# Kernel tuning notes

Hardware: AMD Instinct MI355X
Metric: run time of the kernel (lower is better)

## Reference

```python
"""Hybrid decoder trunk: DEPTH layers, each a single adaLN-modulated mixer sub-layer with DeepNorm post-LayerNorm.

Each layer runs three causal token mixers in parallel on the same modulated, normalised input h:
  A) stick-breaking attention (8 heads x 64), strictly causal, no softmax, no positional encoding;
  B) HGRN2 gated linear recurrence with 128x128 state expansion (4 heads), chunkwise form, layer-wise forget-gate lower bound;
  C) short gated depthwise width-3 causal convolution (512 channels).
All branch inputs, per-branch SiLU gate paths and the three per-channel merge gates come from ONE combined input projection.
Each branch is projected to D_MODEL, the three are merged by sigmoid gates, then one output projection.
Residual: x <- LayerNorm(alpha * x + (1 + gate_c) * y), alpha = (2*DEPTH)^(1/4).

Inputs:  x (BATCH, SEQ, D_MODEL), c (BATCH, D_MODEL), per-layer parameters stacked on a leading DEPTH axis.
Output:  (BATCH, SEQ, D_MODEL).
"""
import jax
import jax.numpy as jnp
from jax import lax
import numpy as np

D_MODEL = 1024
BATCH = 8
SEQ = 2048
DEPTH = 2

SB_HEADS = 8
SB_HEAD_DIM = 64
SB_WIDTH = SB_HEADS * SB_HEAD_DIM
SB_BLOCK = 128
HG_HEADS = 4
HG_HEAD_DIM = 128
HG_WIDTH = HG_HEADS * HG_HEAD_DIM
HG_CHUNK = 64
CONV_WIDTH = 512
CONV_K = 3
N_BRANCH = 3
IN_COLS = 4 * SB_WIDTH + 4 * HG_WIDTH + 4 * CONV_WIDTH + N_BRANCH * D_MODEL
LN_EPS = 1e-5
RMS_EPS = 1e-6


def _standardize(x):
    """Parameter-free LayerNorm over the last axis, float32 statistics, returns float32."""
    xf = x.astype(jnp.float32)
    mu = jnp.mean(xf, axis=-1, keepdims=True)
    xc = xf - mu
    var = jnp.mean(xc * xc, axis=-1, keepdims=True)
    return xc * lax.rsqrt(var + LN_EPS)


def _stick_breaking(q, k, v):
    """q, k, v: (B, S, H, dh). Returns (B, S, H, dh) float32.
    A[t,s] = sigmoid(z_ts) * prod_{s<j<t} (1 - sigmoid(z_tj)), s < t, z = q.k / sqrt(dh)."""
    B, S, H, dh = q.shape
    scale = dh ** -0.5
    qf = q.astype(jnp.float32)
    kf = k.astype(jnp.float32)
    vf = v.astype(jnp.float32)
    outs = []
    for blk in range(S // SB_BLOCK):
        t0 = blk * SB_BLOCK
        t1 = t0 + SB_BLOCK
        z = jnp.einsum('bthd,bshd->bhts', qf[:, t0:t1], kf[:, :t1]) * scale
        mask = jnp.arange(t1)[None, :] < (t0 + jnp.arange(SB_BLOCK))[:, None]
        log_1m_beta = jnp.where(mask, -jax.nn.softplus(z), 0.0)
        log_surv = lax.cumsum(log_1m_beta, axis=3, reverse=True) - log_1m_beta
        a = jnp.where(mask, jnp.exp(jax.nn.log_sigmoid(z) + log_surv), 0.0)
        outs.append(jnp.einsum('bhts,bshd->bthd', a, vf[:, :t1]))
    return jnp.concatenate(outs, axis=1)


def _hgrn2(q, f_pre, i_in, lb):
    """q, f_pre: (B,S,H,dk); i_in: (B,S,H,dv); lb: (H,dk) lower bound.
    f = lb + (1-lb) sigmoid(f_pre); S_t = diag(f_t) S_{t-1} + (1-f_t) i_t^T; o_t = S_t^T q_t.
    Chunkwise: exact in-chunk decays, recurrent state carried across chunks. Returns (B,S,H,dv) float32."""
    B, S, H, dk = q.shape
    dv = i_in.shape[-1]
    n_chunks = S // HG_CHUNK
    f = lb + (1.0 - lb) * jax.nn.sigmoid(f_pre.astype(jnp.float32))
    k = 1.0 - f
    g = jnp.log(f)

    def to_chunks(a):
        return a.reshape(B, n_chunks, HG_CHUNK, H, a.shape[-1]).transpose(1, 0, 3, 2, 4)

    qc = to_chunks(q.astype(jnp.float32))
    kc = to_chunks(k)
    vc = to_chunks(i_in.astype(jnp.float32))
    bc = jnp.cumsum(to_chunks(g), axis=3)
    causal = jnp.tril(jnp.ones((HG_CHUNK, HG_CHUNK), dtype=bool))

    def step(state, inp):
        q_c, k_c, v_c, b_c = inp
        inter = jnp.einsum('bhtd,bhde->bhte', q_c * jnp.exp(b_c), state)
        diff = b_c[:, :, :, None, :] - b_c[:, :, None, :, :]
        decay = jnp.exp(jnp.where(causal[:, :, None], diff, -jnp.inf))
        scores = jnp.einsum('bhtsd,bhsd->bhts', q_c[:, :, :, None, :] * decay, k_c)
        intra = jnp.einsum('bhts,bhse->bhte', scores, v_c)
        b_end = b_c[:, :, -1, :]
        k_dec = k_c * jnp.exp(b_end[:, :, None, :] - b_c)
        new_state = jnp.exp(b_end)[..., None] * state + jnp.einsum('bhsd,bhse->bhde', k_dec, v_c)
        return new_state, inter + intra

    state0 = jnp.zeros((B, H, dk, dv), jnp.float32)
    _, o = lax.scan(step, state0, (qc, kc, vc, bc))
    return o.transpose(1, 0, 3, 2, 4).reshape(B, S, H, dv)


def _short_conv(u, w):
    """Causal depthwise conv over positions. u: (B,S,C), w: (K,C). y_t = sum_k w[k] u_{t-K+1+k}."""
    ch = u.shape[-1]
    return lax.conv_general_dilated(
        u, w[:, None, :].astype(u.dtype), window_strides=(1,), padding=[(CONV_K - 1, 0)],
        dimension_numbers=('NWC', 'WIO', 'NWC'), feature_group_count=ch)


def setup_inputs(seed: int = 0) -> dict:
    key = jax.random.key(seed)
    ks = jax.random.split(key, 12)
    beta = (8.0 * DEPTH) ** -0.25

    def nrm(k, shape, scale):
        return jax.random.normal(k, shape, jnp.float32) * scale

    return {
        "x": nrm(ks[0], (BATCH, SEQ, D_MODEL), 1.0),
        "c": nrm(ks[1], (BATCH, D_MODEL), 1.0),
        "w_mod": nrm(ks[2], (DEPTH, D_MODEL, 3 * D_MODEL), 0.2 * D_MODEL ** -0.5),
        "b_mod": nrm(ks[3], (DEPTH, 3 * D_MODEL), 0.01),
        "w_in": nrm(ks[4], (DEPTH, D_MODEL, IN_COLS), D_MODEL ** -0.5),
        "conv_w": nrm(ks[5], (DEPTH, CONV_K, CONV_WIDTH), CONV_K ** -0.5),
        "hgrn_norm_w": 1.0 + nrm(ks[6], (DEPTH, HG_HEAD_DIM), 0.02),
        "lower_bounds": nrm(ks[7], (DEPTH, HG_WIDTH), 0.1),
        "w_branch": nrm(ks[8], (DEPTH, N_BRANCH, SB_WIDTH, D_MODEL), beta * SB_WIDTH ** -0.5),
        "w_out": nrm(ks[9], (DEPTH, D_MODEL, D_MODEL), beta * D_MODEL ** -0.5),
        "ln_g": 1.0 + nrm(ks[10], (DEPTH, D_MODEL), 0.02),
        "ln_b": nrm(ks[11], (DEPTH, D_MODEL), 0.02),
    }


def reference(x, c, w_mod, b_mod, w_in, conv_w, hgrn_norm_w, lower_bounds, w_branch, w_out, ln_g, ln_b):
    B, S, D = x.shape
    dt = x.dtype
    alpha = (2.0 * DEPTH) ** 0.25
    p = jax.nn.softmax(lower_bounds.astype(jnp.float32), axis=0)
    lbs = jnp.cumsum(p, axis=0) - p[0:1]
    sizes = [SB_WIDTH] * 4 + [HG_WIDTH] * 4 + [CONV_WIDTH] * 4 + [D_MODEL] * N_BRANCH
    splits = np.cumsum(sizes[:-1]).tolist()

    for l in range(DEPTH):
        mod = (c @ w_mod[l] + b_mod[l])[:, None, :]
        shift, scale, gate = jnp.split(mod.astype(jnp.float32), 3, axis=-1)
        h = (_standardize(x) * (1.0 + scale) + shift).astype(dt)

        proj = h @ w_in[l]
        (q_a, k_a, v_a, z_a, q_b, f_b, i_b, z_b,
         pre_c, post_c, u_c, z_c, g_a, g_b, g_c) = jnp.split(proj, splits, axis=-1)

        o_a = _stick_breaking(q_a.reshape(B, S, SB_HEADS, SB_HEAD_DIM),
                              k_a.reshape(B, S, SB_HEADS, SB_HEAD_DIM),
                              v_a.reshape(B, S, SB_HEADS, SB_HEAD_DIM)).reshape(B, S, SB_WIDTH)
        y_a = (o_a * jax.nn.silu(z_a.astype(jnp.float32))).astype(dt)

        o_b = _hgrn2(jax.nn.silu(q_b).reshape(B, S, HG_HEADS, HG_HEAD_DIM),
                     f_b.reshape(B, S, HG_HEADS, HG_HEAD_DIM),
                     i_b.reshape(B, S, HG_HEADS, HG_HEAD_DIM),
                     lbs[l].reshape(HG_HEADS, HG_HEAD_DIM))
        o_b = o_b * lax.rsqrt(jnp.mean(o_b * o_b, axis=-1, keepdims=True) + RMS_EPS)
        o_b = (o_b * hgrn_norm_w[l].astype(jnp.float32)).reshape(B, S, HG_WIDTH)
        y_b = (o_b * jax.nn.silu(z_b.astype(jnp.float32))).astype(dt)

        y_c = post_c * _short_conv(pre_c * u_c, conv_w[l]) * jax.nn.silu(z_c)

        merged = (jax.nn.sigmoid(g_a) * (y_a @ w_branch[l, 0])
                  + jax.nn.sigmoid(g_b) * (y_b @ w_branch[l, 1])
                  + jax.nn.sigmoid(g_c) * (y_c.astype(dt) @ w_branch[l, 2]))
        y = (merged @ w_out[l]).astype(jnp.float32)

        r = alpha * x.astype(jnp.float32) + (1.0 + gate) * y
        x = (_standardize(r) * ln_g[l] + ln_b[l]).astype(dt)
    return x
```

## Files before the change

### kernel.hip

```cpp
#include <hip/hip_runtime.h>
#include <hip/hip_cooperative_groups.h>
#include <cstdio>
#include <cstdint>
namespace cg = cooperative_groups;

#define LAS __attribute__((address_space(3)))
typedef unsigned short bf16_t;
typedef short bf16x8 __attribute__((ext_vector_type(8)));
typedef short s16x4 __attribute__((ext_vector_type(4)));
typedef float f32x2 __attribute__((ext_vector_type(2)));
typedef float f32x4 __attribute__((ext_vector_type(4)));
typedef float f32x16 __attribute__((ext_vector_type(16)));
typedef unsigned u32x2 __attribute__((ext_vector_type(2)));
typedef unsigned u32x4 __attribute__((ext_vector_type(4)));

constexpr int D_MODEL = 1024, BATCH = 8, SEQ = 2048, DEPTH = 2, M_TOK = BATCH * SEQ;
constexpr int IN_COLS = 9216, MIX_COLS = 6144;
constexpr int PITCH = 7168;
constexpr size_t PITCHB = (size_t)PITCH * 2;
constexpr int C_QA = 0, C_KA = 512, C_VA = 1024, C_ZA = 1536, C_QB = 2048, C_FB = 2560, C_IB = 3072, C_ZB = 3584, C_PU = 4096  , C_PZ = 4608  , C_ZC = 5632  , C_H = 6144;
constexpr int C_MERGED = 4096;
constexpr float LN_EPS = 1e-5f, RMS_EPS = 1e-6f;
constexpr float LOG2E = 1.4426950408889634f;
constexpr float QSCALE = 0.125f * LOG2E;
// ... 366 lines not shown
    int d0 = n0;
    if (conv_perm && n0 >= 4096 && n0 < 6144) { const int g = (n0 - 4096) >> 9, ch0 = (n0 - 4096) & 511; d0 = 4096 + 256 * ((ch0 >> 7) + ((g & 1) ? 4 : 0)) + 128 * (g >> 1) + (ch0 & 127); }
    const int kr = lane >> 3, n4 = (lane & 7) * 4;
    f32x4 v[8];
#pragma unroll
    for (int i = 0; i < 8; ++i) v[i] = *(const f32x4*)(W + (size_t)(k0 + 8 * i + kr) * N + n0 + n4);
#pragma unroll
    for (int i = 0; i < 8; ++i) { LAS float* d = scr + (8 * i + kr) * 33 + n4; d[0] = v[i].x; d[1] = v[i].y; d[2] = v[i].z; d[3] = v[i].w; }
    asm volatile("s_waitcnt lgkmcnt(0)" ::: "memory");
    const int c = lane & 7;
#pragma unroll
    for (int j = 0; j < 4; ++j) { const int n = (lane >> 3) + 8 * j; const LAS float* s = scr + (8 * c) * 33 + n;
        u32x4 o; o.x = cvt_pk_bf16(s[0 * 33], s[1 * 33]); o.y = cvt_pk_bf16(s[2 * 33], s[3 * 33]); o.z = cvt_pk_bf16(s[4 * 33], s[5 * 33]); o.w = cvt_pk_bf16(s[6 * 33], s[7 * 33]);
        *(u32x4*)(WT + (size_t)(d0 + n) * ldw + k0 + 8 * c) = o; }
    asm volatile("s_waitcnt lgkmcnt(0)" ::: "memory");
}

__device__ __forceinline__ void row_standardize(f32x4 (&v)[4]) {
    float s = 0.f;
#pragma unroll
    for (int j = 0; j < 4; ++j) s += (v[j].x + v[j].y) + (v[j].z + v[j].w);
    const float mean = wave_sum(s) * (1.f / D_MODEL); float s2 = 0.f;
#pragma unroll
    for (int j = 0; j < 4; ++j) { v[j] = v[j] - mean; s2 += (v[j].x * v[j].x + v[j].y * v[j].y) + (v[j].z * v[j].z + v[j].w * v[j].w); }
    const float rstd = __builtin_amdgcn_rsqf(wave_sum(s2) * (1.f / D_MODEL) + LN_EPS);
#pragma unroll
    for (int j = 0; j < 4; ++j) v[j] = v[j] * rstd;
}
__device__ __forceinline__ void write_h_row(const f32x4 (&v)[4], const float* modb, bf16_t* hrow, int lane) {
#pragma unroll
    for (int j = 0; j < 4; ++j) { const int col = 4 * (lane + 64 * j);
        const f32x4 sh = *(const f32x4*)(modb + col), sc = *(const f32x4*)(modb + 1024 + col);
        const f32x4 h = v[j] * (sc + 1.0f) + sh;
        u32x2 w; w.x = cvt_pk_bf16(h.x, h.y); w.y = cvt_pk_bf16(h.z, h.w);
        *(u32x2*)(hrow + col) = w; }
}

typedef short v4i16_t __attribute__((ext_vector_type(4)));
__device__ __forceinline__ s16x4 vtr(const LAS bf16_t* p) { return __builtin_bit_cast(s16x4, __builtin_amdgcn_ds_read_tr16_b64_v4i16((LAS v4i16_t*)p)); }
constexpr float STICK_DEAD = -44.0f;
__device__ __forceinline__ void attn_unit(LAS unsigned char* lds, bf16_t* ACT, int b, int h, int qb) {
    const int tid = fresh_tid(), lane = tid & 63, r32 = lane & 31, hi = lane >> 5;
    const int wid = __builtin_amdgcn_readfirstlane(tid >> 6);
    bf16_t* base = ACT + (size_t)b * SEQ * PITCH;
    const int tq0 = qb * 256 + wid * 32, tq = tq0 + r32;
    LAS bf16_t* Kw = (LAS bf16_t*)(lds + wid * 9728);
    LAS bf16_t* Vw = Kw + 32 * 72;
    LAS float* stg = (LAS float*)(lds + wid * 9728);
    bf16x8 qr[4];
#pragma unroll
    for (int d0 = 0; d0 < 4; ++d0) qr[d0] = *(const bf16x8*)(base + (size_t)tq * PITCH + C_QA + h * 64 + d0 * 16 + hi * 8);
    f32x16 o0, o1;
#pragma unroll
    for (int r = 0; r < 16; ++r) { o0[r] = 0.f; o1[r] = 0.f; }
    float R = 0.f;
    const int srow = lane >> 3, sch = lane & 7;
    const bf16_t* kg = base + (size_t)srow * PITCH + C_KA + h * 64 + sch * 8;
    const bf16_t* vg = base + (size_t)srow * PITCH + C_VA + h * 64 + sch * 8;
    const LAS bf16_t* vb = Vw + (4 * hi + ((lane & 15) >> 2)) * 80 + 16 * ((lane >> 4) & 1) + 4 * (lane & 3);
    u32x4 kreg[4], vreg[4];
    int kb = tq0;
#pragma unroll
    for (int i = 0; i < 4; ++i) { kreg[i] = *(const u32x4*)(kg + (size_t)(kb + 8 * i) * PITCH); vreg[i] = *(const u32x4*)(vg + (size_t)(kb + 8 * i) * PITCH); }
    for (;;) {
#pragma unroll
        for (int i = 0; i < 4; ++i) { *(LAS u32x4*)(Kw + (srow + 8 * i) * 72 + sch * 8) = kreg[i]; *(LAS u32x4*)(Vw + (srow + 8 * i) * 80 + sch * 8) = vreg[i]; }
        const int kbn = kb - 32;
        if (kbn >= 0) {
#pragma unroll
            for (int i = 0; i < 4; ++i) { kreg[i] = *(const u32x4*)(kg + (size_t)(kbn + 8 * i) * PITCH); vreg[i] = *(const u32x4*)(vg + (size_t)(kbn + 8 * i) * PITCH); }
        }
        f32x16 p0;
#pragma unroll
        for (int r = 0; r < 16; ++r) p0[r] = 0.f;
#pragma unroll
        for (int d0 = 0; d0 < 4; ++d0) {
            const bf16x8 a0 = *(const LAS bf16x8*)(Kw + r32 * 72 + d0 * 16 + hi * 8);
            p0 = __builtin_amdgcn_mfma_f32_32x32x16_bf16(a0, qr[d0], p0, 0, 0, 0);
        }
        float x0[16];
        if (kb < tq0) {
#pragma unroll
            for (int r = 0; r < 16; ++r) { const float z = p0[r]; const float sp = fmaxf(z, 0.f) + lg2(1.0f + ex2(-fabsf(z))); x0[r] = sp; p0[r] = z - sp; }
        } else {
            const int kvl = kb + 4 * hi;
#pragma unroll
            for (int r = 0; r < 16; ++r) { const int kv = kvl + (r & 3) + 8 * (r >> 2);
                const float z = p0[r]; const float sp = fmaxf(z, 0.f) + lg2(1.0f + ex2(-fabsf(z))); const bool ok = kv < tq; x0[r] = ok ? sp : 0.f; p0[r] = ok ? z - sp : -INFINITY; }
        }
        float Gs[4], Gh1[4], Tt[4];
#pragma unroll
        for (int g = 0; g < 4; ++g) Gs[g] = (x0[4 * g] + x0[4 * g + 1]) + (x0[4 * g + 2] + x0[4 * g + 3]);
#pragma unroll
        for (int g = 0; g < 4; ++g) { auto rr = __builtin_amdgcn_permlane32_swap(__float_as_uint(Gs[g]), __float_as_uint(Gs[g]), false, false);
            Gh1[g] = __uint_as_float(rr[1]); Tt[g] = __uint_as_float(rr[0]) + __uint_as_float(rr[1]); }
        float run = R;
#pragma unroll
        for (int g = 3; g >= 0; --g) {
            const float off = hi ? run : run - Gh1[g];
            const int q4 = 4 * g;
            const float s3 = off, s2 = s3 - x0[q4 + 3], s1 = s2 - x0[q4 + 2], s0 = s1 - x0[q4 + 1];
            p0[q4 + 3] = ex2(p0[q4 + 3] + s3); p0[q4 + 2] = ex2(p0[q4 + 2] + s2); p0[q4 + 1] = ex2(p0[q4 + 1] + s1); p0[q4] = ex2(p0[q4] + s0);
            run -= Tt[g];
        }
        R = run;
#pragma unroll
        for (int s = 0; s < 2; ++s) {
            u32x4 w; const int r0 = 8 * s;
            w.x = cvt_pk_bf16(p0[r0], p0[r0 + 1]); w.y = cvt_pk_bf16(p0[r0 + 2], p0[r0 + 3]); w.z = cvt_pk_bf16(p0[r0 + 4], p0[r0 + 5]); w.w = cvt_pk_bf16(p0[r0 + 6], p0[r0 + 7]);
            const bf16x8 af = __builtin_bit_cast(bf16x8, w);
            { const s16x4 lo = vtr(vb + (16 * s) * 80), hh = vtr(vb + (16 * s + 8) * 80);
              const bf16x8 bfr = (bf16x8){lo[0], lo[1], lo[2], lo[3], hh[0], hh[1], hh[2], hh[3]};
              o0 = __builtin_amdgcn_mfma_f32_32x32x16_bf16(af, bfr, o0, 0, 0, 0); }
            { const s16x4 lo = vtr(vb + (16 * s) * 80 + 32), hh = vtr(vb + (16 * s + 8) * 80 + 32);
              const bf16x8 bfr = (bf16x8){lo[0], lo[1], lo[2], lo[3], hh[0], hh[1], hh[2], hh[3]};
              o1 = __builtin_amdgcn_mfma_f32_32x32x16_bf16(af, bfr, o1, 0, 0, 0); }
        }
        if (kbn < 0 || !__any(R > STICK_DEAD)) break;
        kb = kbn;
    }
#pragma unroll
    for (int r = 0; r < 16; ++r) { stg[crow(r, hi) * 68 + r32] = o0[r]; stg[crow(r, hi) * 68 + 32 + r32] = o1[r]; }
    asm volatile("s_waitcnt lgkmcnt(0)" ::: "memory");
#pragma unroll
    for (int i = 0; i < 4; ++i) { const int row = i * 8 + (lane >> 3), ch = lane & 7;
        const f32x4 a = *(const LAS f32x4*)(stg + row * 68 + ch * 8), c = *(const LAS f32x4*)(stg + row * 68 + ch * 8 + 4);
        bf16_t* zp = base + (size_t)(tq0 + row) * PITCH + C_ZA + h * 64 + ch * 8;
        const u32x4 z = *(const u32x4*)zp;
        u32x4 w; w.x = cvt_pk_bf16(a.x * bf_lo(z.x), a.y * bf_hi(z.x)); w.y = cvt_pk_bf16(a.z * bf_lo(z.y), a.w * bf_hi(z.y));
        w.z = cvt_pk_bf16(c.x * bf_lo(z.z), c.y * bf_hi(z.z)); w.w = cvt_pk_bf16(c.z * bf_lo(z.w), c.w * bf_hi(z.w));
        *(u32x4*)zp = w; }
    asm volatile("s_waitcnt lgkmcnt(0)" ::: "memory");
}

__device__ __forceinline__ float layer_lb(const float* lower_bounds, int l, int ch) {
    float mx = -INFINITY;
    for (int i = 0; i < DEPTH; ++i) mx = fmaxf(mx, lower_bounds[i * 512 + ch]);
    float den = 0.f, num = 0.f;
    for (int i = 0; i < DEPTH; ++i) { const float e = __expf(lower_bounds[i * 512 + ch] - mx); den += e; if (i >= 1 && i <= l) num += e; }
    return num / den;
}
template <int MODE>
__device__ __forceinline__ void hgrn_pass(LAS unsigned char* lds, bf16_t* ACT, const Params& P, int l, int bh, int c0, int nc) {
    const int tid = fresh_tid(), lane = tid & 63, r32 = lane & 31, hi = lane >> 5;
    const int wid = __builtin_amdgcn_readfirstlane(tid >> 6);
    LAS bf16_t* Q1 = (LAS bf16_t*)(lds);
    LAS bf16_t* Q2 = (LAS bf16_t*)(lds + 17408);
    LAS bf16_t* K2 = (LAS bf16_t*)(lds + 34816);
    LAS float*  OT = (LAS float*)(lds);
    LAS bf16_t* K3T = (LAS bf16_t*)(lds + 52224);
    LAS bf16_t* VT = (LAS bf16_t*)(lds + 70656);
    LAS bf16_t* Pm = (LAS bf16_t*)(lds + 89088);
    LAS bf16_t* ST = (LAS bf16_t*)(lds + 98304);
    LAS float* SCX = (LAS float*)(lds + 133632);
    const int d = tid & 127, part = tid >> 7, b = bh >> 2, h = bh & 3;
    const float lbv = layer_lb(P.lower_bounds, l, h * 128 + d);
    bf16_t* base = ACT + (size_t)b * SEQ * PITCH + h * 128;
    bf16_t* Ug = (bf16_t*)(P.ws + WS_U) + (size_t)bh * 32 * 16384;
    float* Dg = (float*)(P.ws + WS_DEND) + (size_t)bh * 32 * 128;
    const float* nw = P.hgrn_norm_w + l * 128;
    const int tb = wid & 1, eb = wid >> 1;
    bf16_t fin[16], qin[16], vin[16];
#pragma unroll
    for (int i = 0; i < 16; ++i) { const bf16_t* rp = base + (size_t)(c0 * 64 + 16 * part + i) * PITCH + d; fin[i] = rp[C_FB]; vin[i] = rp[C_IB]; if (MODE == 1) qin[i] = rp[C_QB]; }
    for (int ci = 0; ci < nc; ++ci) {
        const int c = c0 + ci;
        u32x4 stp[4];
        if (MODE == 1) {
#pragma unroll
            for (int i = 0; i < 4; ++i) { const int idx = tid + 512 * i; stp[i] = (c > 0) ? *(const u32x4*)(Ug + (size_t)(c - 1) * 16384 + (idx >> 4) * 128 + (idx & 15) * 8) : (u32x4){0u, 0u, 0u, 0u}; }
        }
        float g2[16], kk[16];
        float runb = 0.f;
#pragma unroll
        for (int i = 0; i < 16; ++i) { const float f = lbv + (1.0f - lbv) * sigmoidf_(bf2f(fin[i])); kk[i] = 1.0f - f; runb += lg2(f); g2[i] = runb; }
        SCX[part * 128 + d] = runb;
        __syncthreads();
        const float t0 = SCX[d], t1 = SCX[128 + d], t2 = SCX[256 + d], t3 = SCX[384 + d];
        const float offp = (part > 0 ? t0 : 0.f) + (part > 1 ? t1 : 0.f) + (part > 2 ? t2 : 0.f);
        const float cmid = t0 + t1, bend = (t0 + t1) + (t2 + t3);
        {
            unsigned k3w[8], vw[8];
#pragma unroll
            for (int i = 0; i < 16; i += 2) {
                const float B0 = offp + g2[i], B1 = offp + g2[i + 1];
                if (MODE == 1) {
                    const float q0 = bf2f(qin[i]), q1 = bf2f(qin[i + 1]);
                    const int t = 16 * part + i;
                    Q1[t * 136 + d] = (bf16_t)(cvt_pk_bf16(q0 * ex2(B0), 0.f) & 0xffffu); Q1[(t + 1) * 136 + d] = (bf16_t)(cvt_pk_bf16(q1 * ex2(B1), 0.f) & 0xffffu);
                    Q2[t * 136 + d] = (bf16_t)(cvt_pk_bf16(q0 * ex2(B0 - cmid), 0.f) & 0xffffu); Q2[(t + 1) * 136 + d] = (bf16_t)(cvt_pk_bf16(q1 * ex2(B1 - cmid), 0.f) & 0xffffu);
                    K2[t * 136 + d] = (bf16_t)(cvt_pk_bf16(kk[i] * ex2(cmid - B0), 0.f) & 0xffffu); K2[(t + 1) * 136 + d] = (bf16_t)(cvt_pk_bf16(kk[i + 1] * ex2(cmid - B1), 0.f) & 0xffffu);
                } else {
                    k3w[i >> 1] = cvt_pk_bf16(kk[i] * ex2(bend - B0), kk[i + 1] * ex2(bend - B1));
                }
                vw[i >> 1] = (unsigned)vin[i] | ((unsigned)vin[i + 1] << 16);
            }
            if (MODE == 0) { *(LAS u32x4*)(K3T + d * 72 + 16 * part) = (u32x4){k3w[0], k3w[1], k3w[2], k3w[3]}; *(LAS u32x4*)(K3T + d * 72 + 16 * part + 8) = (u32x4){k3w[4], k3w[5], k3w[6], k3w[7]}; }
            *(LAS u32x4*)(VT + d * 72 + 16 * part) = (u32x4){vw[0], vw[1], vw[2], vw[3]}; *(LAS u32x4*)(VT + d * 72 + 16 * part + 8) = (u32x4){vw[4], vw[5], vw[6], vw[7]};
        }
        if (MODE == 0) { if (part == 0) Dg[c * 128 + d] = ex2(bend); }
        else {
#pragma unroll
            for (int i = 0; i < 4; ++i) { const int idx = tid + 512 * i; *(LAS u32x4*)(ST + (idx >> 4) * 136 + (idx & 15) * 8) = stp[i]; }
        }
        if (ci + 1 < nc) {
#pragma unroll
            for (int i = 0; i < 16; ++i) { const bf16_t* rp = base + (size_t)((c + 1) * 64 + 16 * part + i) * PITCH + d; fin[i] = rp[C_FB]; vin[i] = rp[C_IB]; if (MODE == 1) qin[i] = rp[C_QB]; }
        }
        __syncthreads();
        if (MODE == 0) {
#pragma unroll
            for (int i = 0; i < 2; ++i) {
                const int db = 2 * (wid & 1) + i;
                f32x16 sa;
#pragma unroll
                for (int r = 0; r < 16; ++r) sa[r] = 0.f;
#pragma unroll
                for (int ks = 0; ks < 4; ++ks) {
                    const bf16x8 a = *(const LAS bf16x8*)(K3T + (32 * db + r32) * 72 + 16 * ks + 8 * hi);
                    const bf16x8 bb = *(const LAS bf16x8*)(VT + (32 * eb + r32) * 72 + 16 * ks + 8 * hi);
                    sa = __builtin_amdgcn_mfma_f32_32x32x16_bf16(a, bb, sa, 0, 0, 0);
                }
#pragma unroll
                for (int g = 0; g < 4; ++g) { u32x2 w; w.x = cvt_pk_bf16(sa[4 * g], sa[4 * g + 1]); w.y = cvt_pk_bf16(sa[4 * g + 2], sa[4 * g + 3]);
                    *(LAS u32x2*)(ST + (32 * eb + r32) * 136 + 32 * db + 8 * g + 4 * hi) = w; }
            }
            __syncthreads();
#pragma unroll
            for (int i = 0; i < 4; ++i) { const int idx = tid + 512 * i;
                *(u32x4*)(Ug + (size_t)c * 16384 + (idx >> 4) * 128 + (idx & 15) * 8) = *(const LAS u32x4*)(ST + (idx >> 4) * 136 + (idx & 15) * 8); }
        } else {
            f32x16 o;
#pragma unroll
            for (int r = 0; r < 16; ++r) o[r] = 0.f;
            if (c > 0) {
#pragma unroll
                for (int ks = 0; ks < 8; ++ks) {
                    const bf16x8 a = *(const LAS bf16x8*)(Q1 + (32 * tb + r32) * 136 + 16 * ks + 8 * hi);
                    const bf16x8 bb = *(const LAS bf16x8*)(ST + (32 * eb + r32) * 136 + 16 * ks + 8 * hi);
                    o = __builtin_amdgcn_mfma_f32_32x32x16_bf16(a, bb, o, 0, 0, 0);
                }
            }
            if (wid < 4) {
                const int stb = wid & 1, ssb = wid >> 1;
                f32x16 sc;
#pragma unroll
                for (int r = 0; r < 16; ++r) sc[r] = 0.f;
                if (!(stb == 0 && ssb == 1)) {
#pragma unroll
                    for (int ks = 0; ks < 8; ++ks) {
                        const bf16x8 a = *(const LAS bf16x8*)(Q2 + (32 * stb + r32) * 136 + 16 * ks + 8 * hi);
                        const bf16x8 bb = *(const LAS bf16x8*)(K2 + (32 * ssb + r32) * 136 + 16 * ks + 8 * hi);
                        sc = __builtin_amdgcn_mfma_f32_32x32x16_bf16(a, bb, sc, 0, 0, 0);
                    }
                }
#pragma unroll
                for (int r = 0; r < 16; ++r) { const int t = 32 * stb + crow(r, hi), s = 32 * ssb + r32;
                    const float v = (s <= t) ? sc[r] : 0.f;
                    Pm[t * 72 + s] = (bf16_t)(cvt_pk_bf16(v, 0.f) & 0xffffu); }
            }
            __syncthreads();
            unsigned zz[8];
#pragma unroll
            for (int i = 0; i < 8; ++i) zz[i] = *(const unsigned*)(base + (size_t)(c * 64 + 8 * wid + i) * PITCH + C_ZB + 2 * lane);
#pragma unroll
            for (int ks = 0; ks < 4; ++ks) {
                const bf16x8 a = *(const LAS bf16x8*)(Pm + (32 * tb + r32) * 72 + 16 * ks + 8 * hi);
                const bf16x8 bb = *(const LAS bf16x8*)(VT + (32 * eb + r32) * 72 + 16 * ks + 8 * hi);
                o = __builtin_amdgcn_mfma_f32_32x32x16_bf16(a, bb, o, 0, 0, 0);
            }
#pragma unroll
            for (int r = 0; r < 16; ++r) OT[(32 * tb + crow(r, hi)) * 132 + 32 * eb + r32] = o[r];
            __syncthreads();
            {
                const f32x2 nwv = *(const f32x2*)(nw + 2 * lane);
#pragma unroll
                for (int i = 0; i < 8; ++i) { const int t = 8 * wid + i;
                    const f32x2 v = *(const LAS f32x2*)(OT + t * 132 + 2 * lane);
                    const float ss = wave_sum(v.x * v.x + v.y * v.y);
                    const float rstd = __builtin_amdgcn_rsqf(ss * (1.0f / 128.0f) + RMS_EPS);
                    unsigned* zp = (unsigned*)(base + (size_t)(c * 64 + t) * PITCH + C_ZB + 2 * lane);
                    *zp = cvt_pk_bf16(v.x * rstd * nwv.x * bf_lo(zz[i]), v.y * rstd * nwv.y * bf_hi(zz[i])); }
            }
        }
    }
    __syncthreads();
}

__device__ __forceinline__ void unpack8(const u32x4 a, float (&o)[8]) {
    o[0] = bf_lo(a.x); o[1] = bf_hi(a.x); o[2] = bf_lo(a.y); o[3] = bf_hi(a.y); o[4] = bf_lo(a.z); o[5] = bf_hi(a.z); o[6] = bf_lo(a.w); o[7] = bf_hi(a.w);
}
__device__ __forceinline__ void conv_item(bf16_t* ACT, const float* cw, int item) {
    const int tid = fresh_tid(), cgp = tid & 63, sub = tid >> 6;
    const int m0 = item * 64 + sub * 8, ch = cgp * 8;
    float w0[8], w1[8], w2[8];
#pragma unroll
    for (int e = 0; e < 8; ++e) { w0[e] = cw[ch + e]; w1[e] = cw[512 + ch + e]; w2[e] = cw[1024 + ch + e]; }
    float p1[8], p2[8];
#pragma unroll
    for (int e = 0; e < 8; ++e) { p1[e] = 0.f; p2[e] = 0.f; }
    if ((m0 % SEQ) != 0) {
        unpack8(*(const u32x4*)(ACT + (size_t)(m0 - 2) * PITCH + C_PU + ch), p2);
        unpack8(*(const u32x4*)(ACT + (size_t)(m0 - 1) * PITCH + C_PU + ch), p1);
    }
    u32x4 pa[8], pzv[8];
#pragma unroll
    for (int i = 0; i < 8; ++i) { const bf16_t* rp = ACT + (size_t)(m0 + i) * PITCH + ch; pa[i] = *(const u32x4*)(rp + C_PU); pzv[i] = *(const u32x4*)(rp + C_PZ); }
#pragma unroll
    for (int i = 0; i < 8; ++i) {
        float pu[8], pz[8], y[8];
        unpack8(pa[i], pu); unpack8(pzv[i], pz);
#pragma unroll
        for (int e = 0; e < 8; ++e) { y[e] = pz[e] * (w0[e] * p2[e] + w1[e] * p1[e] + w2[e] * pu[e]); p2[e] = p1[e]; p1[e] = pu[e]; }
        u32x4 w; w.x = cvt_pk_bf16(y[0], y[1]); w.y = cvt_pk_bf16(y[2], y[3]); w.z = cvt_pk_bf16(y[4], y[5]); w.w = cvt_pk_bf16(y[6], y[7]);
        *(u32x4*)(ACT + (size_t)(m0 + i) * PITCH + C_ZC + ch) = w;
    }
}

__device__ __forceinline__ void convert_weights(const Params& P, int l, LAS unsigned char* lds, int gw, int NGW, int wid, int lane) {
    LAS float* scr = (LAS float*)(lds + wid * 16384);
    unsigned char* ws = P.ws;
    constexpr int I_IN = 16 * (IN_COLS / 32), I_B = 8 * 32, I_O = 16 * 32, I_L = I_IN + 3 * I_B + I_O;
    for (int it = gw; it < I_L; it += NGW) {
        int r = it;
        if (r < I_IN) { transpose_item(P.w_in + (size_t)l * 1024 * IN_COLS, IN_COLS, (bf16_t*)(ws + WS_WIN), 1024, scr, r, lane, true); continue; } r -= I_IN;
        if (r < 3 * I_B) { const int j = r / I_B; transpose_item(P.w_branch + (size_t)(l * 3 + j) * 512 * 1024, 1024, (bf16_t*)(ws + WS_WB) + (size_t)j * 1024 * 1024, 1024, scr, r % I_B, lane); continue; } r -= 3 * I_B;
        transpose_item(P.w_out + (size_t)l * 1024 * 1024, 1024, (bf16_t*)(ws + WS_WO), 1024, scr, r, lane);
    }
}

typedef const __attribute__((address_space(4))) Params* KParamsPtr;
#define XB_TMO      128
#define XB_XCNT(j)  (256  + 64 * (j))
#define XB_XSUB(j)  (1280 + 64 * (j))
#define XB_XGEN(j)  (2304 + 64 * (j))
#define XB_TOP      3328
#define XB_TOPGEN   3392
#define XCD_BAR_WORDS 3456
#define XB_SPIN_CAP (1u << 22)
__device__ __forceinline__ unsigned xb_ld(unsigned* p)              { return __hip_atomic_load(p, __ATOMIC_RELAXED, __HIP_MEMORY_SCOPE_AGENT); }
__device__ __forceinline__ unsigned xb_add(unsigned* p, unsigned v) { return __hip_atomic_fetch_add(p, v, __ATOMIC_RELAXED, __HIP_MEMORY_SCOPE_AGENT); }
__device__ __forceinline__ unsigned xb_xcc_id() { return (unsigned)__builtin_amdgcn_s_getreg((3 << 11) | 20) & 0xFu; }
#define XB_SPIN(cond, bar) do { unsigned _sp = 0; while (cond) { __builtin_amdgcn_s_sleep(1); \
    if ((++_sp & 255u) == 0u) { if (xb_ld(&(bar)[XB_TMO])) break; if (_sp > XB_SPIN_CAP) { atomicAdd(&(bar)[XB_TMO], 1u); break; } } } } while (0)
__device__ __forceinline__ void xcd_barrier_complete(unsigned* bar, unsigned x, unsigned& nloc, unsigned& nx) {
    const unsigned G = gridDim.x * gridDim.y * gridDim.z;
    unsigned sum, cnt, mine, sp = 0u;
    for (;;) {
        sum = 0u; cnt = 0u; mine = 0u;
#pragma unroll
        for (unsigned j = 0; j < 16; ++j) { const unsigned c = xb_ld(&bar[XB_XCNT(j)]); sum += c; cnt += (c > 0u) ? 1u : 0u; mine = (j == x) ? c : mine; }
        if (sum == G) break;
        __builtin_amdgcn_s_sleep(1);
        if ((++sp & 255u) == 0u) { if (xb_ld(&bar[XB_TMO])) break; if (sp > XB_SPIN_CAP) { atomicAdd(&bar[XB_TMO], 1u); break; } }
    }
    nloc = mine > 0u ? mine : 1u; nx = cnt > 0u ? cnt : 1u;
}
__device__ __forceinline__ void xcd_barrier(unsigned* bar, volatile LAS unsigned* st) {
    asm volatile("s_waitcnt vmcnt(0)" ::: "memory");
    __syncthreads();
    if (threadIdx.x == 0) {
        __builtin_amdgcn_s_waitcnt(0);
        const unsigned x = xb_xcc_id();
        unsigned nloc = st[0], nx = st[1];
        if (nloc == 0u) { xcd_barrier_complete(bar, x, nloc, nx); st[0] = nloc; st[1] = nx; }
        const unsigned old = xb_add(&bar[XB_XSUB(x)], 1u);
        const unsigned gen = old / nloc;
        if (old + 1u == (gen + 1u) * nloc) {
            __builtin_amdgcn_fence(__ATOMIC_RELEASE, "agent");
            asm volatile("s_waitcnt vmcnt(0)" ::: "memory");
            const unsigned og = xb_add(&bar[XB_TOP], 1u);
            const unsigned tg = og / nx;
            if (og + 1u == (tg + 1u) * nx) xb_add(&bar[XB_TOPGEN], 1u);
            else XB_SPIN(xb_ld(&bar[XB_TOPGEN]) == tg, bar);
            __builtin_amdgcn_fence(__ATOMIC_ACQUIRE, "agent");
            xb_add(&bar[XB_XGEN(x)], 1u);
            asm volatile("s_waitcnt vmcnt(0)" ::: "memory");
        } else {
            XB_SPIN(xb_ld(&bar[XB_XGEN(x)]) == gen, bar);
            __builtin_amdgcn_fence(__ATOMIC_ACQUIRE, "agent");
            asm volatile("s_waitcnt vmcnt(0)" ::: "memory");
        }
    }
    __syncthreads();
}
#define GRID_SYNC() do { asm volatile("s_waitcnt vmcnt(0) lgkmcnt(0)" ::: "memory"); __syncthreads(); grid.sync(); } while (0)
#define XBAR() do { KParamsPtr qb_ = (KParamsPtr)__builtin_amdgcn_kernarg_segment_ptr(); asm volatile("" : "+s"(qb_)); xcd_barrier((unsigned*)(qb_->ws + WS_CTL), (volatile LAS unsigned*)(lds + LDS_BYTES - 16)); } while (0)
#define PHASE_BEGIN() \
    Params P; { KParamsPtr q_ = (KParamsPtr)__builtin_amdgcn_kernarg_segment_ptr(); asm volatile("" : "+s"(q_)); \
        P.x = q_->x; P.c = q_->c; P.w_mod = q_->w_mod; P.b_mod = q_->b_mod; P.w_in = q_->w_in; P.conv_w = q_->conv_w; P.hgrn_norm_w = q_->hgrn_norm_w; P.lower_bounds = q_->lower_bounds; \
        P.w_branch = q_->w_branch; P.w_out = q_->w_out; P.ln_g = q_->ln_g; P.ln_b = q_->ln_b; P.out = q_->out; P.ws = q_->ws; } \
    int bx = blockIdx.x; asm volatile("" : "+s"(bx)); \
    const int G = gridDim.x; \
    const int vcu = (G % 8 == 0) ? (bx % 8) * (G / 8) + bx / 8 : bx; \
    unsigned char* const ws = P.ws; \
    float* const modp = (float*)(ws + WS_MOD); \
    bf16_t* const ACT = (bf16_t*)(ws + WS_ACT); \
    (void)vcu; (void)modp; (void)ACT;
#define WAVE_IDS() \
    const int tid = fresh_tid(), lane = tid & 63, wid = __builtin_amdgcn_readfirstlane(tid >> 6); \
    const int gw = vcu * 8 + wid, NGW = G * 8; (void)lane; (void)gw; (void)NGW;

__global__ void __launch_bounds__(NTHREADS, 2) fwd_megakernel(Params Pk) {
    extern __shared__ __attribute__((aligned(16))) unsigned char lds_raw[];
    LAS unsigned char* lds = (LAS unsigned char*)lds_raw;
    cg::grid_group grid = cg::this_grid();
    if (__builtin_expect(gridDim.y == 4242u, 0)) GRID_SYNC();
    if (threadIdx.x < 4) ((LAS unsigned*)(lds + LDS_BYTES - 16))[threadIdx.x] = 0u;
    __syncthreads();
    if (threadIdx.x == 0) { KParamsPtr q0_ = (KParamsPtr)__builtin_amdgcn_kernarg_segment_ptr(); (void)xb_add(&((unsigned*)(q0_->ws + WS_CTL))[XB_XCNT(xb_xcc_id())], 1u); }

    {
        PHASE_BEGIN(); WAVE_IDS();
        float* modpart = (float*)(ws + WS_MODP);
        LAS float* red = (LAS float*)lds;
        for (int u = bx; u < DEPTH * 192; u += G) {
            const int l = u / 192, r = u % 192, n = (r >> 2) * 64 + lane, kq = r & 3;
            float accb[8];
#pragma unroll
            for (int b = 0; b < 8; ++b) accb[b] = 0.f;
            const float* wp = P.w_mod + ((size_t)l * 1024 + 256 * kq + 32 * wid) * 3072 + n;
            const float* cp = P.c + 256 * kq + 32 * wid;
#pragma unroll 16
            for (int k = 0; k < 32; ++k) { const float wv = wp[(size_t)k * 3072];
#pragma unroll
                for (int b = 0; b < 8; ++b) accb[b] += cp[b * 1024 + k] * wv; }
            __syncthreads();
#pragma unroll
            for (int b = 0; b < 8; ++b) red[(wid * 8 + b) * 64 + lane] = accb[b];
            __syncthreads();
            { const int b = wid; float sacc = 0.f;
#pragma unroll
              for (int w = 0; w < 8; ++w) sacc += red[(w * 8 + b) * 64 + lane];
              modpart[(((size_t)kq * DEPTH + l) * 8 + b) * 3072 + n] = sacc; }
        }
        __syncthreads();
        convert_weights(P, 0, lds, gw, NGW, wid, lane);
    }
    XBAR();
    {
        PHASE_BEGIN(); WAVE_IDS();
        const float* modpart = (const float*)(ws + WS_MODP);
        for (int i = bx * NTHREADS + tid; i < DEPTH * 8 * 3072; i += G * NTHREADS) {
            const int l = i / (8 * 3072), n = i % 3072;
            float v = P.b_mod[l * 3072 + n];
#pragma unroll
            for (int kq = 0; kq < 4; ++kq) v += modpart[(size_t)kq * DEPTH * 8 * 3072 + i];
            modp[i] = v;
        }
        LAS float* ms = (LAS float*)lds;
        for (int rg = bx; rg < M_TOK / 64; rg += G) {
            const int b = (rg * 64) / SEQ;
            __syncthreads();
            { const int i4 = tid * 4; f32x4 v = *(const f32x4*)(P.b_mod + i4);
#pragma unroll
              for (int kq = 0; kq < 4; ++kq) v = v + *(const f32x4*)(modpart + ((size_t)kq * DEPTH * 8 + b) * 3072 + i4);
              *(LAS f32x4*)(ms + i4) = v; }
            __syncthreads();
#pragma unroll
            for (int it = 0; it < 2; ++it) {
                f32x4 v[4][4];
#pragma unroll
                for (int q = 0; q < 4; ++q) { const int m = rg * 64 + wid * 8 + it * 4 + q;
#pragma unroll
                    for (int j = 0; j < 4; ++j) v[q][j] = *(const f32x4*)(P.x + (size_t)m * D_MODEL + 4 * (lane + 64 * j)); }
#pragma unroll
                for (int q = 0; q < 4; ++q) { const int m = rg * 64 + wid * 8 + it * 4 + q;
                    row_standardize(v[q]);
                    bf16_t* hrow = ACT + (size_t)m * PITCH + C_H;
#pragma unroll
                    for (int j = 0; j < 4; ++j) { const int col = 4 * (lane + 64 * j);
                        const f32x4 sh = *(const LAS f32x4*)(ms + col), sc = *(const LAS f32x4*)(ms + 1024 + col);
                        const f32x4 hv = v[q][j] * (sc + 1.0f) + sh;
                        u32x2 w; w.x = cvt_pk_bf16(hv.x, hv.y); w.y = cvt_pk_bf16(hv.z, hv.w);
                        *(u32x2*)(hrow + col) = w; } }
            }
        }
    }
    XBAR();

    for (int l = 0; l < DEPTH; ++l) {
        {
            PHASE_BEGIN();
            SchedP1 S{(const char*)ACT + C_H * 2, (const char*)(ws + WS_WIN), G, vcu};
            EpiP1 E{ACT};
            pg8::gemm_phase<EpiP1, SchedP1>(lds, (unsigned)PITCHB, 2048u, S, E);
        }
        XBAR();
        {
            PHASE_BEGIN();
            for (int u = bx; u < 256; u += G) hgrn_pass<0>(lds, ACT, P, l, u >> 3, (u & 7) * 4, 4);
        }
        {
            PHASE_BEGIN();
            for (int k = bx; k < 256; k += G) {
                __syncthreads(); attn_unit(lds, ACT, (k & 63) >> 3, k & 7, 7 - (k >> 6));
                const int a2 = 511 - k;
                __syncthreads(); attn_unit(lds, ACT, (a2 & 63) >> 3, a2 & 7, 7 - (a2 >> 6));
            }
            for (int ci = bx; ci < 256; ci += G) conv_item(ACT, P.conv_w + (size_t)l * 3 * 512, ci);
        }
        XBAR();
        {
            PHASE_BEGIN();
            const int tid2 = fresh_tid();
            for (int g = bx * NTHREADS + tid2; g < 32 * 4096; g += G * NTHREADS) {
                const int bh = g >> 12, rem = g & 4095, dg = rem & 31;
                bf16_t* up = (bf16_t*)(ws + WS_U) + (size_t)bh * 32 * 16384 + (rem >> 5) * 128 + dg * 4;
                const float* dp = (const float*)(ws + WS_DEND) + (size_t)bh * 32 * 128 + dg * 4;
                f32x4 S = (f32x4){0.f, 0.f, 0.f, 0.f};
                for (int c0 = 0; c0 < 32; c0 += 8) {
                    u32x2 uu[8]; f32x4 dd[8];
#pragma unroll
                    for (int k = 0; k < 8; ++k) { uu[k] = *(const u32x2*)(up + (size_t)(c0 + k) * 16384); dd[k] = *(const f32x4*)(dp + (c0 + k) * 128); }
#pragma unroll
                    for (int k = 0; k < 8; ++k) {
                        S = dd[k] * S + (f32x4){bf_lo(uu[k].x), bf_hi(uu[k].x), bf_lo(uu[k].y), bf_hi(uu[k].y)};
                        u32x2 w; w.x = cvt_pk_bf16(S[0], S[1]); w.y = cvt_pk_bf16(S[2], S[3]);
                        *(u32x2*)(up + (size_t)(c0 + k) * 16384) = w; }
                }
            }
        }
        XBAR();
        {
            PHASE_BEGIN();
            for (int u = bx; u < 256; u += G) hgrn_pass<1>(lds, ACT, P, l, u >> 3, (u & 7) * 4, 4);
        }
        XBAR();
        {
            PHASE_BEGIN();
            SchedP3 S{(const char*)ACT, (const char*)(ws + WS_WIN) + (size_t)MIX_COLS * 2048, (const char*)(ws + WS_WB), G, vcu};
            EpiP3 E{(unsigned char*)ACT};
            pg8::gemm_phase<EpiP3, SchedP3>(lds, (unsigned)PITCHB, 2048u, S, E);
        }
        XBAR();
        {
            PHASE_BEGIN(); WAVE_IDS();
            SchedP4 S{(const char*)ACT, (const char*)(ws + WS_WO), G, vcu};
            unsigned* pc = (unsigned*)(ws + WS_CTL + CTL_PANEL);
            unsigned long long* xb = (unsigned long long*)(ws + WS_X);
            const bool more = (l + 1 < DEPTH);
            PanelStats st1{xb + (size_t)(2 * l) * 65536, pc + (2 * l) * 4096, LN_EPS};
            PanelStats st2{xb + (size_t)(2 * l + 1) * 65536, pc + (2 * l + 1) * 4096, LN_EPS};
            EpiP4F E{l == 0 ? P.x : P.out, P.out, modp + (size_t)l * 8 * 3072 + 2048, P.ln_g + l * 1024, P.ln_b + l * 1024, more ? modp + (size_t)(l + 1) * 8 * 3072 : nullptr, ACT, st1, st2};
            pg8::gemm_phase<EpiP4F, SchedP4>(lds, (unsigned)PITCHB, 2048u, S, E);
            if (more) { __syncthreads(); convert_weights(P, l + 1, lds, gw, NGW, wid, lane); }
        }
        if (l + 1 < DEPTH) XBAR();
    }
}

extern "C" void kernel_launch(void* const* d_in, const int* in_sizes, int n_in, void* d_out, int out_size, void* d_ws, size_t ws_size, hipStream_t stream) {
    static int grid_blocks = 0;
    if (grid_blocks == 0) {
        if (n_in != 12 || out_size != M_TOK * D_MODEL || ws_size < WS_END) { fprintf(stderr, "kernel_launch: unexpected shapes (n_in %d, out %d, ws %zu < %zu)\n", n_in, out_size, ws_size, (size_t)WS_END); grid_blocks = -1; return; }
        int dev = 0, cus = 0, per_cu = 0;
        hipGetDevice(&dev);
        hipDeviceGetAttribute(&cus, hipDeviceAttributeMultiprocessorCount, dev);
        hipFuncSetAttribute((const void*)fwd_megakernel, hipFuncAttributeMaxDynamicSharedMemorySize, LDS_BYTES);
        hipOccupancyMaxActiveBlocksPerMultiprocessor(&per_cu, (const void*)fwd_megakernel, NTHREADS, LDS_BYTES);
        (void)hipGetLastError();
        if (per_cu < 1) per_cu = 1;
        grid_blocks = cus > 256 ? 256 : cus;
        if (grid_blocks != 256) fprintf(stderr, "kernel_launch: %d CUs reported; this kernel is laid out for 256 workgroups\n", cus);
        if (grid_blocks <= 0) grid_blocks = 256;
    }
    if (grid_blocks < 0) return;
    (void)hipMemsetAsync((char*)d_ws + WS_CTL, 0, CTL_BYTES, stream);
    Params p{};
    p.x = (const float*)d_in[0]; p.c = (const float*)d_in[1]; p.w_mod = (const float*)d_in[2]; p.b_mod = (const float*)d_in[3]; p.w_in = (const float*)d_in[4];
    p.conv_w = (const float*)d_in[5]; p.hgrn_norm_w = (const float*)d_in[6]; p.lower_bounds = (const float*)d_in[7]; p.w_branch = (const float*)d_in[8];
    p.w_out = (const float*)d_in[9]; p.ln_g = (const float*)d_in[10]; p.ln_b = (const float*)d_in[11]; p.out = (float*)d_out; p.ws = (unsigned char*)d_ws;
    void* args[] = {&p};
    hipError_t e = hipLaunchCooperativeKernel((const void*)fwd_megakernel, dim3(grid_blocks), dim3(NTHREADS), args, LDS_BYTES, stream);
    if (e != hipSuccess) fprintf(stderr, "cooperative launch failed: %s (grid %d)\n", hipGetErrorString(e), grid_blocks);
}
```

Baseline: 1.239 ms.

## Carry HGRN2 chunk state in registers within each 4-chunk group

The HGRN2 state pass now accumulates the decayed state across the 4 chunks a block owns in MFMA accumulators, scaling by the per-chunk decay each step. It writes only one state per group of chunks instead of one per chunk, so the global state buffer and the cross-block prefix scan shrink from 32 to 8 steps. The output pass loads the group's incoming state once and advances it locally with extra MFMAs per chunk, rather than reloading a prefix-scanned state from global memory. In exchange, the output pass does more per-block matrix work and holds more registers.

```diff
diff --git a/kernel.hip b/kernel.hip
--- a/kernel.hip
+++ b/kernel.hip
@@ -542,24 +542,35 @@
     LAS bf16_t* VT = (LAS bf16_t*)(lds + 70656);
     LAS bf16_t* Pm = (LAS bf16_t*)(lds + 89088);
     LAS bf16_t* ST = (LAS bf16_t*)(lds + 98304);
+    LAS float* DEND = (LAS float*)(lds + 133120);
     LAS float* SCX = (LAS float*)(lds + 133632);
-    const int d = tid & 127, part = tid >> 7, b = bh >> 2, h = bh & 3;
+    const int d = tid & 127, part = tid >> 7, b = bh >> 2, h = bh & 3, grp = c0 / nc;
     const float lbv = layer_lb(P.lower_bounds, l, h * 128 + d);
     bf16_t* base = ACT + (size_t)b * SEQ * PITCH + h * 128;
-    bf16_t* Ug = (bf16_t*)(P.ws + WS_U) + (size_t)bh * 32 * 16384;
-    float* Dg = (float*)(P.ws + WS_DEND) + (size_t)bh * 32 * 128;
+    bf16_t* Ug = (bf16_t*)(P.ws + WS_U) + (size_t)bh * 8 * 16384;
+    float* Dg = (float*)(P.ws + WS_DEND) + (size_t)bh * 8 * 128;
     const float* nw = P.hgrn_norm_w + l * 128;
     const int tb = wid & 1, eb = wid >> 1;
     bf16_t fin[16], qin[16], vin[16];
 #pragma unroll
     for (int i = 0; i < 16; ++i) { const bf16_t* rp = base + (size_t)(c0 * 64 + 16 * part + i) * PITCH + d; fin[i] = rp[C_FB]; vin[i] = rp[C_IB]; if (MODE == 1) qin[i] = rp[C_QB]; }
+    f32x16 sa[2];
+#pragma unroll
+    for (int r = 0; r < 16; ++r) { sa[0][r] = 0.f; sa[1][r] = 0.f; }
+    float bsum = 0.f;
+    if (MODE == 1) {
+        for (int i = 0; i < 4; ++i) { const int idx = tid + 512 * i;
+            const u32x4 v = (grp > 0) ? *(const u32x4*)(Ug + (size_t)(grp - 1) * 16384 + (idx >> 4) * 128 + (idx & 15) * 8) : (u32x4){0u, 0u, 0u, 0u};
+            *(LAS u32x4*)(ST + (idx >> 4) * 136 + (idx & 15) * 8) = v; }
+        __syncthreads();
+#pragma unroll
+        for (int i = 0; i < 2; ++i) { const int db = 2 * (wid & 1) + i;
+#pragma unroll
+            for (int g = 0; g < 4; ++g) { const u32x2 w = *(const LAS u32x2*)(ST + (32 * eb + r32) * 136 + 32 * db + 8 * g + 4 * hi);
+                sa[i][4 * g] = bf_lo(w.x); sa[i][4 * g + 1] = bf_hi(w.x); sa[i][4 * g + 2] = bf_lo(w.y); sa[i][4 * g + 3] = bf_hi(w.y); } }
+    }
     for (int ci = 0; ci < nc; ++ci) {
         const int c = c0 + ci;
-        u32x4 stp[4];
-        if (MODE == 1) {
-#pragma unroll
-            for (int i = 0; i < 4; ++i) { const int idx = tid + 512 * i; stp[i] = (c > 0) ? *(const u32x4*)(Ug + (size_t)(c - 1) * 16384 + (idx >> 4) * 128 + (idx & 15) * 8) : (u32x4){0u, 0u, 0u, 0u}; }
-        }
         float g2[16], kk[16];
         float runb = 0.f;
 #pragma unroll
@@ -569,6 +580,8 @@
         const float t0 = SCX[d], t1 = SCX[128 + d], t2 = SCX[256 + d], t3 = SCX[384 + d];
         const float offp = (part > 0 ? t0 : 0.f) + (part > 1 ? t1 : 0.f) + (part > 2 ? t2 : 0.f);
         const float cmid = t0 + t1, bend = (t0 + t1) + (t2 + t3);
+        bsum += bend;
+        if (part == 0) DEND[d] = ex2(bend);
         {
             unsigned k3w[8], vw[8];
 #pragma unroll
@@ -580,18 +593,12 @@
                     Q1[t * 136 + d] = (bf16_t)(cvt_pk_bf16(q0 * ex2(B0), 0.f) & 0xffffu); Q1[(t + 1) * 136 + d] = (bf16_t)(cvt_pk_bf16(q1 * ex2(B1), 0.f) & 0xffffu);
                     Q2[t * 136 + d] = (bf16_t)(cvt_pk_bf16(q0 * ex2(B0 - cmid), 0.f) & 0xffffu); Q2[(t + 1) * 136 + d] = (bf16_t)(cvt_pk_bf16(q1 * ex2(B1 - cmid), 0.f) & 0xffffu);
                     K2[t * 136 + d] = (bf16_t)(cvt_pk_bf16(kk[i] * ex2(cmid - B0), 0.f) & 0xffffu); K2[(t + 1) * 136 + d] = (bf16_t)(cvt_pk_bf16(kk[i + 1] * ex2(cmid - B1), 0.f) & 0xffffu);
-                } else {
-                    k3w[i >> 1] = cvt_pk_bf16(kk[i] * ex2(bend - B0), kk[i + 1] * ex2(bend - B1));
                 }
+                k3w[i >> 1] = cvt_pk_bf16(kk[i] * ex2(bend - B0), kk[i + 1] * ex2(bend - B1));
                 vw[i >> 1] = (unsigned)vin[i] | ((unsigned)vin[i + 1] << 16);
             }
-            if (MODE == 0) { *(LAS u32x4*)(K3T + d * 72 + 16 * part) = (u32x4){k3w[0], k3w[1], k3w[2], k3w[3]}; *(LAS u32x4*)(K3T + d * 72 + 16 * part + 8) = (u32x4){k3w[4], k3w[5], k3w[6], k3w[7]}; }
+            *(LAS u32x4*)(K3T + d * 72 + 16 * part) = (u32x4){k3w[0], k3w[1], k3w[2], k3w[3]}; *(LAS u32x4*)(K3T + d * 72 + 16 * part + 8) = (u32x4){k3w[4], k3w[5], k3w[6], k3w[7]};
             *(LAS u32x4*)(VT + d * 72 + 16 * part) = (u32x4){vw[0], vw[1], vw[2], vw[3]}; *(LAS u32x4*)(VT + d * 72 + 16 * part + 8) = (u32x4){vw[4], vw[5], vw[6], vw[7]};
-        }
-        if (MODE == 0) { if (part == 0) Dg[c * 128 + d] = ex2(bend); }
-        else {
-#pragma unroll
-            for (int i = 0; i < 4; ++i) { const int idx = tid + 512 * i; *(LAS u32x4*)(ST + (idx >> 4) * 136 + (idx & 15) * 8) = stp[i]; }
         }
         if (ci + 1 < nc) {
 #pragma unroll
@@ -602,23 +609,15 @@
 #pragma unroll
             for (int i = 0; i < 2; ++i) {
                 const int db = 2 * (wid & 1) + i;
-                f32x16 sa;
-#pragma unroll
-                for (int r = 0; r < 16; ++r) sa[r] = 0.f;
+#pragma unroll
+                for (int r = 0; r < 16; ++r) sa[i][r] *= DEND[32 * db + crow(r, hi)];
 #pragma unroll
                 for (int ks = 0; ks < 4; ++ks) {
                     const bf16x8 a = *(const LAS bf16x8*)(K3T + (32 * db + r32) * 72 + 16 * ks + 8 * hi);
                     const bf16x8 bb = *(const LAS bf16x8*)(VT + (32 * eb + r32) * 72 + 16 * ks + 8 * hi);
-                    sa = __builtin_amdgcn_mfma_f32_32x32x16_bf16(a, bb, sa, 0, 0, 0);
+                    sa[i] = __builtin_amdgcn_mfma_f32_32x32x16_bf16(a, bb, sa[i], 0, 0, 0);
                 }
-#pragma unroll
-                for (int g = 0; g < 4; ++g) { u32x2 w; w.x = cvt_pk_bf16(sa[4 * g], sa[4 * g + 1]); w.y = cvt_pk_bf16(sa[4 * g + 2], sa[4 * g + 3]);
-                    *(LAS u32x2*)(ST + (32 * eb + r32) * 136 + 32 * db + 8 * g + 4 * hi) = w; }
-            }
-            __syncthreads();
-#pragma unroll
-            for (int i = 0; i < 4; ++i) { const int idx = tid + 512 * i;
-                *(u32x4*)(Ug + (size_t)c * 16384 + (idx >> 4) * 128 + (idx & 15) * 8) = *(const LAS u32x4*)(ST + (idx >> 4) * 136 + (idx & 15) * 8); }
+            }
         } else {
             f32x16 o;
 #pragma unroll
@@ -661,6 +660,23 @@
             }
 #pragma unroll
             for (int r = 0; r < 16; ++r) OT[(32 * tb + crow(r, hi)) * 132 + 32 * eb + r32] = o[r];
+            if (ci + 1 < nc) {
+#pragma unroll
+                for (int i = 0; i < 2; ++i) {
+                    const int db = 2 * (wid & 1) + i;
+#pragma unroll
+                    for (int r = 0; r < 16; ++r) sa[i][r] *= DEND[32 * db + crow(r, hi)];
+#pragma unroll
+                    for (int ks = 0; ks < 4; ++ks) {
+                        const bf16x8 a = *(const LAS bf16x8*)(K3T + (32 * db + r32) * 72 + 16 * ks + 8 * hi);
+                        const bf16x8 bb = *(const LAS bf16x8*)(VT + (32 * eb + r32) * 72 + 16 * ks + 8 * hi);
+                        sa[i] = __builtin_amdgcn_mfma_f32_32x32x16_bf16(a, bb, sa[i], 0, 0, 0);
+                    }
+#pragma unroll
+                    for (int g = 0; g < 4; ++g) { u32x2 w; w.x = cvt_pk_bf16(sa[i][4 * g], sa[i][4 * g + 1]); w.y = cvt_pk_bf16(sa[i][4 * g + 2], sa[i][4 * g + 3]);
+                        *(LAS u32x2*)(ST + (32 * eb + r32) * 136 + 32 * db + 8 * g + 4 * hi) = w; }
+                }
+            }
             __syncthreads();
             {
                 const f32x2 nwv = *(const f32x2*)(nw + 2 * lane);
@@ -673,6 +689,19 @@
                     *zp = cvt_pk_bf16(v.x * rstd * nwv.x * bf_lo(zz[i]), v.y * rstd * nwv.y * bf_hi(zz[i])); }
             }
         }
+    }
+    if (MODE == 0) {
+        __syncthreads();
+#pragma unroll
+        for (int i = 0; i < 2; ++i) { const int db = 2 * (wid & 1) + i;
+#pragma unroll
+            for (int g = 0; g < 4; ++g) { u32x2 w; w.x = cvt_pk_bf16(sa[i][4 * g], sa[i][4 * g + 1]); w.y = cvt_pk_bf16(sa[i][4 * g + 2], sa[i][4 * g + 3]);
+                *(LAS u32x2*)(ST + (32 * eb + r32) * 136 + 32 * db + 8 * g + 4 * hi) = w; } }
+        __syncthreads();
+#pragma unroll
+        for (int i = 0; i < 4; ++i) { const int idx = tid + 512 * i;
+            *(u32x4*)(Ug + (size_t)grp * 16384 + (idx >> 4) * 128 + (idx & 15) * 8) = *(const LAS u32x4*)(ST + (idx >> 4) * 136 + (idx & 15) * 8); }
+        if (part == 0) Dg[grp * 128 + d] = ex2(bsum);
     }
     __syncthreads();
 }
@@ -896,19 +925,17 @@
             const int tid2 = fresh_tid();
             for (int g = bx * NTHREADS + tid2; g < 32 * 4096; g += G * NTHREADS) {
                 const int bh = g >> 12, rem = g & 4095, dg = rem & 31;
-                bf16_t* up = (bf16_t*)(ws + WS_U) + (size_t)bh * 32 * 16384 + (rem >> 5) * 128 + dg * 4;
-                const float* dp = (const float*)(ws + WS_DEND) + (size_t)bh * 32 * 128 + dg * 4;
+                bf16_t* up = (bf16_t*)(ws + WS_U) + (size_t)bh * 8 * 16384 + (rem >> 5) * 128 + dg * 4;
+                const float* dp = (const float*)(ws + WS_DEND) + (size_t)bh * 8 * 128 + dg * 4;
                 f32x4 S = (f32x4){0.f, 0.f, 0.f, 0.f};
-                for (int c0 = 0; c0 < 32; c0 += 8) {
-                    u32x2 uu[8]; f32x4 dd[8];
-#pragma unroll
-                    for (int k = 0; k < 8; ++k) { uu[k] = *(const u32x2*)(up + (size_t)(c0 + k) * 16384); dd[k] = *(const f32x4*)(dp + (c0 + k) * 128); }
-#pragma unroll
-                    for (int k = 0; k < 8; ++k) {
-                        S = dd[k] * S + (f32x4){bf_lo(uu[k].x), bf_hi(uu[k].x), bf_lo(uu[k].y), bf_hi(uu[k].y)};
-                        u32x2 w; w.x = cvt_pk_bf16(S[0], S[1]); w.y = cvt_pk_bf16(S[2], S[3]);
-                        *(u32x2*)(up + (size_t)(c0 + k) * 16384) = w; }
-                }
+                u32x2 uu[8]; f32x4 dd[8];
+#pragma unroll
+                for (int k = 0; k < 8; ++k) { uu[k] = *(const u32x2*)(up + (size_t)k * 16384); dd[k] = *(const f32x4*)(dp + k * 128); }
+#pragma unroll
+                for (int k = 0; k < 8; ++k) {
+                    S = dd[k] * S + (f32x4){bf_lo(uu[k].x), bf_hi(uu[k].x), bf_lo(uu[k].y), bf_hi(uu[k].y)};
+                    u32x2 w; w.x = cvt_pk_bf16(S[0], S[1]); w.y = cvt_pk_bf16(S[2], S[3]);
+                    *(u32x2*)(up + (size_t)k * 16384) = w; }
             }
         }
         XBAR();
```

New measurement: 1.219 ms. No clear change (-1.6%).
